# Kernel optimization log

Hardware: AMD Instinct MI355X
Metric: run time of the kernel (lower is better)

Reference implementation:

```python
"""Interleaved hybrid decoder trunk: 2 layers, short gated conv mixer / chunked causal spatial-gating mixer, each followed by a causal ConvFFN.

Inputs:
  x          (BATCH, SEQ, D_MODEL) float32 residual stream
  parameters stacked per mixer type (A: short-conv layers, B: spatial-gating layers) and per layer for the FFN.
Output:
  (BATCH, SEQ, D_MODEL) float32, after the final RMSNorm.
"""
import jax, jax.numpy as jnp
from jax import lax

D_MODEL = 2048
BATCH = 2
SEQ = 8192
DEPTH = 2

N_MIXERS = 2
CONV_WIDTH = 3
CHUNK = 128
SG_GROUPS = 8
SG_WIDTH = D_MODEL
D_FF = 5632
RMS_EPS = 1e-5
N_A = (DEPTH + 1) // 2
N_B = DEPTH // 2


def rmsnorm(x, g):
    xf = x.astype(jnp.float32)
    inv = lax.rsqrt(jnp.mean(xf * xf, axis=-1, keepdims=True) + RMS_EPS)
    return (xf * inv).astype(x.dtype) * g


def causal_dwconv3(x, w):
    """Depthwise causal conv over positions. x: (B,S,C), w: (3,C); y[t] = w0 x[t-2] + w1 x[t-1] + w2 x[t]."""
    s = x.shape[1]
    xp = jnp.pad(x, ((0, 0), (CONV_WIDTH - 1, 0), (0, 0)))
    return xp[:, :s] * w[0] + xp[:, 1:s + 1] * w[1] + xp[:, 2:s + 2] * w[2]


def short_conv_mixer(h, w_in, w_conv, w_out):
    """y = W_out( B * conv3( C * xs ) ), [B, C, xs] = W_in h."""
    bcx = jnp.einsum('bsd,de->bse', h, w_in)
    gb, gc, xs = jnp.split(bcx, 3, axis=-1)
    y = gb * causal_dwconv3(gc * xs, w_conv)
    return jnp.einsum('bsd,de->bse', y, w_out)


def spatial_gating_mixer(h, w_in, v_norm, w_s, b_s, w_out):
    """gMLP spatial gating inside 128-position chunks, causal (lower-triangular W_s per head group)."""
    bsz, s, _ = h.shape
    z = jax.nn.gelu(jnp.einsum('bsd,de->bse', h, w_in))
    u, v = jnp.split(z, 2, axis=-1)
    v = rmsnorm(v, v_norm)
    n_chunks = s // CHUNK
    vr = v.reshape(bsz, n_chunks, CHUNK, SG_GROUPS, SG_WIDTH // SG_GROUPS)
    mask = jnp.tril(jnp.ones((CHUNK, CHUNK), dtype=w_s.dtype))
    ws = w_s * mask
    mixed = jnp.einsum('hts,bnshc->bnthc', ws, vr) + b_s.T[None, None, :, :, None]
    gate = mixed.reshape(bsz, s, SG_WIDTH)
    return jnp.einsum('bsd,de->bse', u * gate, w_out)


def conv_ffn(h, w_up, conv_w, conv_b, w_down):
    """Gated MLP with a causal depthwise conv between up-projection and activation."""
    up = jnp.einsum('bsd,df->bsf', h, w_up)
    up = causal_dwconv3(up, conv_w) + conv_b
    g, a = jnp.split(up, 2, axis=-1)
    return jnp.einsum('bsf,fd->bsd', jax.nn.silu(g) * a, w_down)


def setup_inputs(seed: int = 0) -> dict:
    key = jax.random.key(seed)
    ks = jax.random.split(key, 20)
    f32 = jnp.float32
    D = D_MODEL
    def nrm(k, shape, scale):
        return jax.random.normal(k, shape, f32) * scale
    def gain(k, shape):
        return 1.0 + 0.02 * jax.random.normal(k, shape, f32)
    return {
        "x": nrm(ks[0], (BATCH, SEQ, D), 1.0),
        "a_norm": gain(ks[1], (N_A, D)),
        "a_in": nrm(ks[2], (N_A, D, 3 * D), D ** -0.5),
        "a_conv": nrm(ks[3], (N_A, CONV_WIDTH, D), CONV_WIDTH ** -0.5),
        "a_out": nrm(ks[4], (N_A, D, D), D ** -0.5),
        "b_norm": gain(ks[5], (N_B, D)),
        "b_in": nrm(ks[6], (N_B, D, 2 * SG_WIDTH), D ** -0.5),
        "b_vnorm": gain(ks[7], (N_B, SG_WIDTH)),
        "b_ws": nrm(ks[8], (N_B, SG_GROUPS, CHUNK, CHUNK), CHUNK ** -0.5),
        "b_bs": gain(ks[9], (N_B, SG_GROUPS, CHUNK)),
        "b_out": nrm(ks[10], (N_B, SG_WIDTH, D), SG_WIDTH ** -0.5),
        "f_norm": gain(ks[11], (DEPTH, D)),
        "f_up": nrm(ks[12], (DEPTH, D, 2 * D_FF), D ** -0.5),
        "f_conv_w": nrm(ks[13], (DEPTH, CONV_WIDTH, 2 * D_FF), CONV_WIDTH ** -0.5),
        "f_conv_b": nrm(ks[14], (DEPTH, 2 * D_FF), 0.01),
        "f_down": nrm(ks[15], (DEPTH, D_FF, D), D_FF ** -0.5),
        "final_norm": gain(ks[16], (D,)),
    }


def reference(x, a_norm, a_in, a_conv, a_out, b_norm, b_in, b_vnorm, b_ws, b_bs, b_out,
              f_norm, f_up, f_conv_w, f_conv_b, f_down, final_norm):
    for i in range(DEPTH):
        j = i // N_MIXERS
        if i % N_MIXERS == 0:
            h = rmsnorm(x, a_norm[j])
            x = x + short_conv_mixer(h, a_in[j], a_conv[j], a_out[j])
        else:
            h = rmsnorm(x, b_norm[j])
            x = x + spatial_gating_mixer(h, b_in[j], b_vnorm[j], b_ws[j], b_bs[j], b_out[j])
        h = rmsnorm(x, f_norm[i])
        x = x + conv_ffn(h, f_up[i], f_conv_w[i], f_conv_b[i], f_down[i])
    return rmsnorm(x, final_norm)
```

## Files before the change

kernel.hip:

```cpp
#include <hip/hip_runtime.h>
#include <hip/hip_cooperative_groups.h>
#include <cstdio>
namespace cg = cooperative_groups;

#define LAS __attribute__((address_space(3)))
typedef unsigned short bf16_t;
typedef short bf16x8 __attribute__((ext_vector_type(8)));
typedef float f32x4 __attribute__((ext_vector_type(4)));
typedef unsigned u32x4 __attribute__((ext_vector_type(4)));
typedef unsigned u32x2 __attribute__((ext_vector_type(2)));

constexpr int DM = 2048, SEQ = 8192, MROWS = 16384, DFF = 5632, NUP = 11264, NAIN = 6144, NBIN = 4096;
constexpr float RMS_EPS = 1e-5f;
constexpr size_t MiB = 1u << 20;
constexpr size_t OFF_SS = 0;
constexpr size_t OFF_BAR = 512 * 1024;
constexpr size_t OFF_W_AIN = 1 * MiB;
constexpr size_t OFF_W_AOUT = OFF_W_AIN + 24 * MiB;
constexpr size_t OFF_W_UP0 = OFF_W_AOUT + 8 * MiB;
constexpr size_t OFF_W_DN0 = OFF_W_UP0 + 44 * MiB;
constexpr size_t OFF_W_BIN = OFF_W_DN0 + 22 * MiB;
constexpr size_t OFF_W_BOUT = OFF_W_BIN + 16 * MiB;
constexpr size_t OFF_W_UP1 = OFF_W_BOUT + 8 * MiB;
constexpr size_t OFF_W_DN1 = OFF_W_UP1 + 44 * MiB;
constexpr size_t OFF_XB = OFF_W_DN1 + 22 * MiB;
constexpr size_t OFF_BIG = OFF_XB + 64 * MiB;
constexpr size_t OFF_HALO = OFF_BIG + 352 * MiB;
constexpr size_t WS_NEED = OFF_HALO + 22 * MiB;

constexpr int LDS_BYTES = 132096;

__device__ __forceinline__ unsigned cvt_pk_bf16(float lo, float hi) { unsigned r; asm volatile("v_cvt_pk_bf16_f32 %0, %1, %2" : "=v"(r) : "v"(lo), "v"(hi)); return r; }
__device__ __forceinline__ float bf_lo(unsigned w) { return __uint_as_float(w << 16); }
__device__ __forceinline__ float bf_hi(unsigned w) { return __uint_as_float(w & 0xffff0000u); }
__device__ __forceinline__ float wave_sum(float v) {
#pragma unroll
    for (int o = 1; o < 64; o <<= 1) v += __shfl_xor(v, o);
    return v;
}
__device__ __forceinline__ float fast_rcp(float x) { return __builtin_amdgcn_rcpf(x); }
__device__ __forceinline__ float gelu_tanh(float x) {
    const float u = 0.7978845608028654f * (x + 0.044715f * x * x * x);
    return x * fast_rcp(1.0f + __builtin_amdgcn_exp2f(-2.8853900817779268f * u));
}
__device__ __forceinline__ float silu(float x) { return x * fast_rcp(1.0f + __builtin_amdgcn_exp2f(-1.4426950408889634f * x)); }
__device__ __forceinline__ float inv_rms(float ss) { return 1.0f / sqrtf(ss * (1.0f / DM) + RMS_EPS); }


#define XB_TMO      128
#define XB_XCNT(j)  (256  + 64 * (j))
#define XB_XSUB(j)  (1280 + 64 * (j))
#define XB_XGEN(j)  (2304 + 64 * (j))
#define XB_TOP      3328
#define XB_TOPGEN   3392
#define XCD_BAR_WORDS 3456
#define XB_SPIN_CAP (1u << 22)
__device__ __forceinline__ unsigned xb_ld(unsigned* p)              { return __hip_atomic_load(p, __ATOMIC_RELAXED, __HIP_MEMORY_SCOPE_AGENT); }
__device__ __forceinline__ unsigned xb_add(unsigned* p, unsigned v) { return __hip_atomic_fetch_add(p, v, __ATOMIC_RELAXED, __HIP_MEMORY_SCOPE_AGENT); }
__device__ __forceinline__ unsigned xb_xcc_id() { return (unsigned)__builtin_amdgcn_s_getreg((3 << 11) | 20) & 0xFu; }
#define XB_SPIN(cond, bar) do { unsigned _sp = 0; while (cond) { __builtin_amdgcn_s_sleep(1); \
    if ((++_sp & 255u) == 0u) { if (xb_ld(&(bar)[XB_TMO])) break; if (_sp > XB_SPIN_CAP) { atomicAdd(&(bar)[XB_TMO], 1u); break; } } } } while (0)
struct XcdBarrier { unsigned* bar; unsigned x; volatile LAS unsigned* st; };
__device__ __forceinline__ XcdBarrier xcd_barrier_post(unsigned* bar, volatile LAS unsigned* st) {
    XcdBarrier b; b.bar = bar; b.x = xb_xcc_id(); b.st = st;
    if (threadIdx.x == 0) (void)xb_add(&bar[XB_XCNT(b.x)], 1u);
    return b;
}
__device__ __forceinline__ void xcd_barrier_complete(unsigned* bar, unsigned x, unsigned& nloc, unsigned& nx) {
    const unsigned G = gridDim.x * gridDim.y * gridDim.z;
    unsigned sum, cnt, mine, sp = 0u;
    for (;;) {
        sum = 0u; cnt = 0u; mine = 0u;
#pragma unroll
        for (unsigned j = 0; j < 16; ++j) { const unsigned c = xb_ld(&bar[XB_XCNT(j)]); sum += c; cnt += (c > 0u) ? 1u : 0u; mine = (j == x) ? c : mine; }
        if (sum == G) break;
        __builtin_amdgcn_s_sleep(1);
        if ((++sp & 255u) == 0u) { if (xb_ld(&bar[XB_TMO])) break; if (sp > XB_SPIN_CAP) { atomicAdd(&bar[XB_TMO], 1u); break; } }
    }
    nloc = mine > 0u ? mine : 1u; nx = cnt > 0u ? cnt : 1u;
}
__device__ __forceinline__ void xcd_barrier(const XcdBarrier& b) {
    asm volatile("s_waitcnt vmcnt(0)" ::: "memory");
    __syncthreads();
    if (threadIdx.x == 0) {
        unsigned* bar = b.bar;
        __builtin_amdgcn_s_waitcnt(0);
        unsigned nloc = b.st[0], nx = b.st[1];
        if (nloc == 0u) { xcd_barrier_complete(bar, b.x, nloc, nx); b.st[0] = nloc; b.st[1] = nx; }
        const unsigned old = xb_add(&bar[XB_XSUB(b.x)], 1u);
        const unsigned gen = old / nloc;
        if (old + 1u == (gen + 1u) * nloc) {
            __builtin_amdgcn_fence(__ATOMIC_RELEASE, "agent");
            asm volatile("s_waitcnt vmcnt(0)" ::: "memory");
            const unsigned og = xb_add(&bar[XB_TOP], 1u);
            const unsigned tg = og / nx;
            if (og + 1u == (tg + 1u) * nx) xb_add(&bar[XB_TOPGEN], 1u);
            else XB_SPIN(xb_ld(&bar[XB_TOPGEN]) == tg, bar);
            __builtin_amdgcn_fence(__ATOMIC_ACQUIRE, "agent");
            xb_add(&bar[XB_XGEN(b.x)], 1u);
            asm volatile("s_waitcnt vmcnt(0)" ::: "memory");
        } else {
            XB_SPIN(xb_ld(&bar[XB_XGEN(b.x)]) == gen, bar);
            __builtin_amdgcn_fence(__ATOMIC_ACQUIRE, "agent");
            asm volatile("s_waitcnt vmcnt(0)" ::: "memory");
        }
    }
    __syncthreads();
}

constexpr int BM = 256, BK = 64, HALF = 128, HTB = HALF * BK * 2, NXCD = 8, WGM = 8;
__device__ __forceinline__ int lds_byte(int r, int c) { const int st = (r >> 4) * 2 + (c >> 5), rr = r & 15, cc = c & 31, ob = rr * 64 + cc * 2; return st * 1024 + (ob ^ (((ob >> 9) & 1) << 5)); }
__device__ __forceinline__ void stage_rc(int b, int& R, int& C) { const int st = b / 1024, sb = b % 1024, swz = sb ^ (((sb >> 9) & 1) << 5); R = (st >> 1) * 16 + swz / 64; C = (st & 1) * 32 + (swz % 64) / 2; }
__device__ __forceinline__ int perm32(int rho) { const int n = rho >> 4, i = rho & 15; return 8 * (i >> 2) + 4 * n + (i & 3); }

struct Unit { int pm, pn; };
struct StaticOrder {
    int nM, nN, nwg, G, c;
    __device__ void init(int M, int N, int G_, int c_) { nM = M / BM; nN = N / BM; nwg = nM * nN; G = G_; c = c_; }
    __device__ bool next(int i, Unit& u) const {
        const long L = (long)i * G + c; if (L >= nwg) return false;
        int wgid = (int)L; { const int q = nwg / NXCD, r = nwg % NXCD, xcd = wgid % NXCD, off = wgid / NXCD; wgid = (xcd < r ? xcd * (q + 1) : r * (q + 1) + (xcd - r) * q) + off; }
        const int nig = WGM * nN, gid = wgid / nig, fm = gid * WGM, gsz = (nM - fm) < WGM ? (nM - fm) : WGM;
        u.pm = fm + ((wgid % nig) % gsz); u.pn = (wgid % nig) / gsz; return true;
    }
};

template <int MODE> struct Epi {
    bf16_t* O; int ldo; const float* ss_in; float* ss_out; const float* base; float* outf; bf16_t* xb; bf16_t* halo;
    __device__ __forceinline__ void operator()(const f32x4 (&acc)[2][2][4][2], const Unit& u, int wr, int wc, int fr, int fq) const {
        const int row0 = u.pm * BM + wr * 64 + fr, col0 = u.pn * BM + wc * 32 + 8 * fq;
#pragma unroll
        for (int ai = 0; ai < 2; ++ai)
#pragma unroll
            for (int m = 0; m < 4; ++m) {
                const int row = row0 + ai * HALF + m * 16;
                if (MODE != 3) {
                    const float inv = inv_rms(ss_in[row]);
                    float sq = 0.f;
#pragma unroll
                    for (int bj = 0; bj < 2; ++bj) {
                        f32x4 v0 = acc[ai][bj][m][0] * inv, v1 = acc[ai][bj][m][1] * inv;
                        if (MODE == 2) {
#pragma unroll
                            for (int j = 0; j < 4; ++j) { v0[j] = gelu_tanh(v0[j]); v1[j] = gelu_tanh(v1[j]); sq += v0[j] * v0[j] + v1[j] * v1[j]; }
                        }
                        u32x4 w; w.x = cvt_pk_bf16(v0[0], v0[1]); w.y = cvt_pk_bf16(v0[2], v0[3]); w.z = cvt_pk_bf16(v1[0], v1[1]); w.w = cvt_pk_bf16(v1[2], v1[3]);
                        *(u32x4*)(O + (size_t)row * ldo + col0 + bj * HALF) = w;
                        if (MODE == 1) { if ((m & 1) && fr >= 14) *(u32x4*)(halo + (size_t)((row >> 5) * 2 + (fr - 14)) * NUP + col0 + bj * HALF) = w; }
                    }
                    if (MODE == 2) {
                        if (u.pn >= 8) { sq += __shfl_xor(sq, 16); sq += __shfl_xor(sq, 32); if (fq == 0) atomicAdd(ss_out + row, sq); }
                    }
                } else {
                    float sq = 0.f;
#pragma unroll
                    for (int bj = 0; bj < 2; ++bj) {
                        const size_t off = (size_t)row * DM + col0 + bj * HALF;
                        const f32x4 b0 = *(const f32x4*)(base + off), b1 = *(const f32x4*)(base + off + 4);
                        const f32x4 v0 = acc[ai][bj][m][0] + b0, v1 = acc[ai][bj][m][1] + b1;
                        *(f32x4*)(outf + off) = v0; *(f32x4*)(outf + off + 4) = v1;
                        u32x4 w; w.x = cvt_pk_bf16(v0[0], v0[1]); w.y = cvt_pk_bf16(v0[2], v0[3]); w.z = cvt_pk_bf16(v1[0], v1[1]); w.w = cvt_pk_bf16(v1[2], v1[3]);
                        *(u32x4*)(xb + off) = w;
#pragma unroll
                        for (int j = 0; j < 4; ++j) sq += v0[j] * v0[j] + v1[j] * v1[j];
                    }
                    sq += __shfl_xor(sq, 16); sq += __shfl_xor(sq, 32);
                    if (fq == 0) atomicAdd(ss_out + row, sq);
                }
            }
    }
};

template <class EpiT>
__device__ __forceinline__ void gemm_phase(LAS unsigned char* lds, const bf16_t* A, int lda, const bf16_t* Bt, int Mg, int N, int K, const EpiT& E) {
    const int tid = threadIdx.x, wid = __builtin_amdgcn_readfirstlane(tid >> 6), lane = tid & 63, wr = wid >> 2, wc = wid & 3, fr = lane & 15, fq = lane >> 4;
    const int nt = K / BK;
    StaticOrder S; S.init(Mg, N, (int)gridDim.x, (int)blockIdx.x);
    unsigned voffA[2], voffB[2];
#pragma unroll
    for (int i = 0; i < 2; ++i) { int R, C; stage_rc(tid * 16 + i * 8192, R, C); const int Rb = (R & ~31) + perm32(R & 31);
        voffA[i] = (unsigned)(R * lda + C) * 2u; voffB[i] = (unsigned)(Rb * K + C) * 2u; }
    const size_t kstep = (size_t)(BK * 2);
    const size_t hstepA = (size_t)HALF * lda * 2, hstepB = (size_t)HALF * K * 2;
    const size_t tstepA = 2 * hstepA, tstepB = 2 * hstepB;
    const unsigned ldsw = (unsigned)wid * 1024u;
    const int aoff = lds_byte(wr * 64 + fr, fq * 8), boff = lds_byte(wc * 32 + fr, fq * 8);
#define PG8_SA(b, h) (((b) * 2 + (h)) * HTB)
#define PG8_SB(b, h) ((4 + (b) * 2 + (h)) * HTB)
#define PG8_STAGE(bufoff, gbase, voff) do { _Pragma("unroll") for (int _i = 0; _i < 2; ++_i) \
        __builtin_amdgcn_global_load_lds((const unsigned*)((const char*)(gbase) + (voff)[_i]), (LAS unsigned*)(lds + (bufoff) + ldsw + _i * 8192), 16, 0, 0); } while (0)
#define PG8_LDA(dst, b, h) do { _Pragma("unroll") for (int m = 0; m < 4; ++m) _Pragma("unroll") for (int k = 0; k < 2; ++k) dst[m][k] = *(const LAS bf16x8*)(lds + PG8_SA(b, h) + aoff + m * 2048 + k * 1024); } while (0)
#define PG8_LDB(dst, b, h) do { _Pragma("unroll") for (int n = 0; n < 2; ++n) _Pragma("unroll") for (int k = 0; k < 2; ++k) dst[n][k] = *(const LAS bf16x8*)(lds + PG8_SB(b, h) + boff + n * 2048 + k * 1024); } while (0)
#define PG8_MMA(ai, bj, At, Bt_) do { __builtin_amdgcn_s_setprio(1); _Pragma("unroll") for (int m = 0; m < 4; ++m) _Pragma("unroll") for (int n = 0; n < 2; ++n) _Pragma("unroll") for (int k = 0; k < 2; ++k) \
        acc[ai][bj][m][n] = __builtin_amdgcn_mfma_f32_16x16x32_bf16(Bt_[n][k], At[m][k], acc[ai][bj][m][n], 0, 0, 0); __builtin_amdgcn_s_setprio(0); } while (0)
#define PG8_WAIT_V(n) asm volatile("s_waitcnt vmcnt(" #n ")" ::: "memory")
#define PG8_WAIT_L(n) asm volatile("s_waitcnt lgkmcnt(" #n ")" ::: "memory")
#define PG8_BAR __builtin_amdgcn_s_barrier()
#define PG8_SCHED __builtin_amdgcn_sched_barrier(0)
    Unit cur, nxt; int ui = 0;
    if (!S.next(0, cur)) return;
    f32x4 acc[2][2][4][2];
#pragma unroll
    for (int a = 0; a < 2; ++a)
#pragma unroll
        for (int b = 0; b < 2; ++b)
#pragma unroll
            for (int m = 0; m < 4; ++m)
#pragma unroll
                for (int n = 0; n < 2; ++n) acc[a][b][m][n] = (f32x4){0.f, 0.f, 0.f, 0.f};
    bf16x8 At[4][2], B0[2][2], B1[2][2];
    const char* cA = (const char*)A + (size_t)cur.pm * tstepA; const char* cB = (const char*)Bt + (size_t)cur.pn * tstepB;
    PG8_STAGE(PG8_SB(0, 0), cB, voffB); PG8_STAGE(PG8_SA(0, 0), cA, voffA); PG8_STAGE(PG8_SB(0, 1), cB + hstepB, voffB); PG8_STAGE(PG8_SA(0, 1), cA + hstepA, voffA);
    if (wr == 1) PG8_BAR;
    PG8_WAIT_V(4); PG8_BAR;
    PG8_STAGE(PG8_SB(1, 0), cB + kstep, voffB); PG8_STAGE(PG8_SA(1, 0), cA + kstep, voffA); PG8_STAGE(PG8_SB(1, 1), cB + hstepB + kstep, voffB);
    PG8_WAIT_V(6); PG8_BAR;
    for (;;) {
// ... 18 lines not shown
            PG8_BAR; PG8_WAIT_L(0); PG8_MMA(0, 1, At, B1); PG8_BAR;
            PG8_LDA(At, 1, 1); PG8_STAGE(PG8_SA(1, 0), a3, voffA);
            PG8_BAR; PG8_WAIT_L(0); PG8_MMA(1, 0, At, B0); PG8_BAR; PG8_SCHED;
            PG8_STAGE(PG8_SB(1, 1), b3 + hstepB, voffB);
            PG8_WAIT_V(6); PG8_BAR; PG8_MMA(1, 1, At, B1); PG8_BAR;
        }
        E(acc, cur, wr, wc, fr, fq);
        if (!has_next) break;
#pragma unroll
        for (int a = 0; a < 2; ++a)
#pragma unroll
            for (int b = 0; b < 2; ++b)
#pragma unroll
                for (int m = 0; m < 4; ++m)
#pragma unroll
                    for (int n = 0; n < 2; ++n) acc[a][b][m][n] = (f32x4){0.f, 0.f, 0.f, 0.f};
        cur = nxt; cA = nA; cB = nB; ++ui;
    }
    PG8_WAIT_V(0);
    if (wr == 0) PG8_BAR;
    PG8_BAR;
#undef PG8_SA
#undef PG8_SB
#undef PG8_STAGE
#undef PG8_LDA
#undef PG8_LDB
#undef PG8_MMA
#undef PG8_WAIT_V
#undef PG8_WAIT_L
#undef PG8_BAR
#undef PG8_SCHED
}

__device__ __forceinline__ void p0_transpose_item(const float* W, int K, int N, bf16_t* WT, const float* gain, LAS float* scr, int item, int lane) {
    const int nblk = N / 32, kb = item / nblk, nb = item % nblk, k0 = 64 * kb, n0 = 32 * nb;
#pragma unroll
    for (int i = 0; i < 32; ++i) { const int kk = 2 * i + (lane >> 5); const float gk = gain ? gain[k0 + kk] : 1.0f; scr[kk * 33 + (lane & 31)] = W[(size_t)(k0 + kk) * N + n0 + (lane & 31)] * gk; }
    asm volatile("s_waitcnt lgkmcnt(0)" ::: "memory");
    const int c = lane & 7;
#pragma unroll
    for (int j = 0; j < 4; ++j) { const int n = (lane >> 3) + 8 * j; const LAS float* s = scr + (8 * c) * 33 + n;
        u32x4 o; o.x = cvt_pk_bf16(s[0 * 33], s[1 * 33]); o.y = cvt_pk_bf16(s[2 * 33], s[3 * 33]); o.z = cvt_pk_bf16(s[4 * 33], s[5 * 33]); o.w = cvt_pk_bf16(s[6 * 33], s[7 * 33]);
        *(u32x4*)(WT + (size_t)(n0 + n) * K + k0 + 8 * c) = o; }
    asm volatile("s_waitcnt lgkmcnt(0)" ::: "memory");
}

struct Params { const float* in[17]; float* out; unsigned char* ws; };

__device__ __forceinline__ void phase0(const Params& p, LAS unsigned char* lds, int gw, int NGW, int wave, int lane) {
    unsigned char* ws = p.ws;
    LAS float* scr = (LAS float*)(lds + wave * 16384);
    constexpr int I_AIN = (DM / 64) * (NAIN / 32), I_SQ = (DM / 64) * (DM / 32), I_UP = (DM / 64) * (NUP / 32), I_DN = (DFF / 64) * (DM / 32), I_BIN = (DM / 64) * (NBIN / 32);
    constexpr int NITEMS = I_AIN + 2 * I_SQ + 2 * I_UP + 2 * I_DN + I_BIN;
    for (int it = gw; it < NITEMS; it += NGW) {
        int r = it;
        if (r < I_AIN) { p0_transpose_item(p.in[2], DM, NAIN, (bf16_t*)(ws + OFF_W_AIN), p.in[1], scr, r, lane); continue; } r -= I_AIN;
        if (r < I_SQ) { p0_transpose_item(p.in[4], DM, DM, (bf16_t*)(ws + OFF_W_AOUT), nullptr, scr, r, lane); continue; } r -= I_SQ;
        if (r < I_UP) { p0_transpose_item(p.in[12], DM, NUP, (bf16_t*)(ws + OFF_W_UP0), p.in[11], scr, r, lane); continue; } r -= I_UP;
        if (r < I_DN) { p0_transpose_item(p.in[15], DFF, DM, (bf16_t*)(ws + OFF_W_DN0), nullptr, scr, r, lane); continue; } r -= I_DN;
        if (r < I_BIN) { p0_transpose_item(p.in[6], DM, NBIN, (bf16_t*)(ws + OFF_W_BIN), p.in[5], scr, r, lane); continue; } r -= I_BIN;
        if (r < I_SQ) { p0_transpose_item(p.in[10], DM, DM, (bf16_t*)(ws + OFF_W_BOUT), nullptr, scr, r, lane); continue; } r -= I_SQ;
        if (r < I_UP) { p0_transpose_item(p.in[12] + (size_t)DM * NUP, DM, NUP, (bf16_t*)(ws + OFF_W_UP1), p.in[11] + DM, scr, r, lane); continue; } r -= I_UP;
        p0_transpose_item(p.in[15] + (size_t)DFF * DM, DFF, DM, (bf16_t*)(ws + OFF_W_DN1), nullptr, scr, r, lane);
    }
    float* ss = (float*)(ws + OFF_SS);
    bf16_t* xb = (bf16_t*)(ws + OFF_XB);
    for (int m = gw; m < MROWS; m += NGW) {
        const f32x4* xr = (const f32x4*)(p.in[0] + (size_t)m * DM) + lane;
        f32x4 v[8]; float s = 0.f;
#pragma unroll
        for (int j = 0; j < 8; ++j) { v[j] = xr[64 * j]; s += (v[j][0] * v[j][0] + v[j][1] * v[j][1]) + (v[j][2] * v[j][2] + v[j][3] * v[j][3]); }
        s = wave_sum(s);
        u32x2* o = (u32x2*)(xb + (size_t)m * DM) + lane;
#pragma unroll
        for (int j = 0; j < 8; ++j) { u32x2 w; w.x = cvt_pk_bf16(v[j][0], v[j][1]); w.y = cvt_pk_bf16(v[j][2], v[j][3]); o[64 * j] = w; }
        if (lane == 0) ss[m] = s;
    }
    if (gw < 8) { unsigned* bw = (unsigned*)(ws + OFF_BAR); for (int i = gw * 64 + lane; i < 3456; i += 512) bw[i] = 0u; }
    for (int i = gw * 64 + lane; i < 5 * MROWS; i += NGW * 64) ss[MROWS + i] = 0.f;
}

__device__ __forceinline__ void phase_mixA(bf16_t* bcx, const float* cw, int gw, int NGW, int lane) {
    for (int it = gw; it < (MROWS / 32) * 4; it += NGW) {
        const int seg = it >> 2, cb = it & 3, t0 = seg * 32, j = cb * 512 + lane * 8;
        float w0[8], w1[8], w2[8], pm2[8], pm1[8];
#pragma unroll
        for (int q = 0; q < 2; ++q) { const f32x4 a = *(const f32x4*)(cw + j + 4 * q), b = *(const f32x4*)(cw + DM + j + 4 * q), c = *(const f32x4*)(cw + 2 * DM + j + 4 * q);
#pragma unroll
            for (int e = 0; e < 4; ++e) { w0[4 * q + e] = a[e]; w1[4 * q + e] = b[e]; w2[4 * q + e] = c[e]; } }
        if ((t0 & (SEQ - 1)) == 0) {
#pragma unroll
            for (int e = 0; e < 8; ++e) { pm2[e] = 0.f; pm1[e] = 0.f; }
        } else {
            const bf16_t* r2 = bcx + (size_t)(t0 - 2) * NAIN + j; const bf16_t* r1 = bcx + (size_t)(t0 - 1) * NAIN + j;
            const u32x4 c2 = *(const u32x4*)(r2 + DM), x2 = *(const u32x4*)(r2 + 2 * DM), c1 = *(const u32x4*)(r1 + DM), x1 = *(const u32x4*)(r1 + 2 * DM);
#pragma unroll
            for (int e = 0; e < 4; ++e) { pm2[2 * e] = bf_lo(c2[e]) * bf_lo(x2[e]); pm2[2 * e + 1] = bf_hi(c2[e]) * bf_hi(x2[e]); pm1[2 * e] = bf_lo(c1[e]) * bf_lo(x1[e]); pm1[2 * e + 1] = bf_hi(c1[e]) * bf_hi(x1[e]); }
        }
#pragma unroll 4
        for (int r = 0; r < 32; ++r) {
            bf16_t* rp = bcx + (size_t)(t0 + r) * NAIN + j;
            const u32x4 gb = *(const u32x4*)rp, gc = *(const u32x4*)(rp + DM), xs = *(const u32x4*)(rp + 2 * DM);
            float y[8];
#pragma unroll
            for (int e = 0; e < 4; ++e) {
                const float p0 = bf_lo(gc[e]) * bf_lo(xs[e]), p1 = bf_hi(gc[e]) * bf_hi(xs[e]);
                y[2 * e] = bf_lo(gb[e]) * (w0[2 * e] * pm2[2 * e] + w1[2 * e] * pm1[2 * e] + w2[2 * e] * p0);
                y[2 * e + 1] = bf_hi(gb[e]) * (w0[2 * e + 1] * pm2[2 * e + 1] + w1[2 * e + 1] * pm1[2 * e + 1] + w2[2 * e + 1] * p1);
                pm2[2 * e] = pm1[2 * e]; pm2[2 * e + 1] = pm1[2 * e + 1]; pm1[2 * e] = p0; pm1[2 * e + 1] = p1;
            }
            u32x4 w; w.x = cvt_pk_bf16(y[0], y[1]); w.y = cvt_pk_bf16(y[2], y[3]); w.z = cvt_pk_bf16(y[4], y[5]); w.w = cvt_pk_bf16(y[6], y[7]);
            *(u32x4*)rp = w;
        }
    }
}

__device__ __forceinline__ void phase_ffn_act(bf16_t* up, const bf16_t* halo, const float* cw, const float* cbias, int gw, int NGW, int lane) {
    for (int it = gw; it < (MROWS / 32) * 11; it += NGW) {
        const int seg = it / 11, cb = it - seg * 11, t0 = seg * 32, j = cb * 512 + lane * 8;
        float wg0[8], wg1[8], wg2[8], wa0[8], wa1[8], wa2[8], bg[8], ba[8], g2[8], g1[8], a2[8], a1[8];
#pragma unroll
        for (int q = 0; q < 2; ++q) {
            const f32x4 x0 = *(const f32x4*)(cw + j + 4 * q), x1 = *(const f32x4*)(cw + NUP + j + 4 * q), x2 = *(const f32x4*)(cw + 2 * NUP + j + 4 * q);
            const f32x4 y0 = *(const f32x4*)(cw + DFF + j + 4 * q), y1 = *(const f32x4*)(cw + NUP + DFF + j + 4 * q), y2 = *(const f32x4*)(cw + 2 * NUP + DFF + j + 4 * q);
            const f32x4 b0 = *(const f32x4*)(cbias + j + 4 * q), b1 = *(const f32x4*)(cbias + DFF + j + 4 * q);
#pragma unroll
            for (int e = 0; e < 4; ++e) { wg0[4 * q + e] = x0[e]; wg1[4 * q + e] = x1[e]; wg2[4 * q + e] = x2[e]; wa0[4 * q + e] = y0[e]; wa1[4 * q + e] = y1[e]; wa2[4 * q + e] = y2[e]; bg[4 * q + e] = b0[e]; ba[4 * q + e] = b1[e]; }
        }
        if ((t0 & (SEQ - 1)) == 0) {
#pragma unroll
            for (int e = 0; e < 8; ++e) { g2[e] = 0.f; g1[e] = 0.f; a2[e] = 0.f; a1[e] = 0.f; }
        } else {
            const bf16_t* h2 = halo + (size_t)((seg - 1) * 2) * NUP + j; const bf16_t* h1 = h2 + NUP;
            const u32x4 G2 = *(const u32x4*)h2, A2 = *(const u32x4*)(h2 + DFF), G1 = *(const u32x4*)h1, A1 = *(const u32x4*)(h1 + DFF);
#pragma unroll
            for (int e = 0; e < 4; ++e) { g2[2 * e] = bf_lo(G2[e]); g2[2 * e + 1] = bf_hi(G2[e]); a2[2 * e] = bf_lo(A2[e]); a2[2 * e + 1] = bf_hi(A2[e]);
                g1[2 * e] = bf_lo(G1[e]); g1[2 * e + 1] = bf_hi(G1[e]); a1[2 * e] = bf_lo(A1[e]); a1[2 * e + 1] = bf_hi(A1[e]); }
        }
#pragma unroll 4
        for (int r = 0; r < 32; ++r) {
            bf16_t* rp = up + (size_t)(t0 + r) * NUP + j;
            const u32x4 Gv = *(const u32x4*)rp, Av = *(const u32x4*)(rp + DFF);
            float y[8];
#pragma unroll
            for (int e = 0; e < 8; ++e) {
                const float gcur = (e & 1) ? bf_hi(Gv[e >> 1]) : bf_lo(Gv[e >> 1]);
                const float acur = (e & 1) ? bf_hi(Av[e >> 1]) : bf_lo(Av[e >> 1]);
                const float cgv = wg0[e] * g2[e] + wg1[e] * g1[e] + wg2[e] * gcur + bg[e];
                const float cav = wa0[e] * a2[e] + wa1[e] * a1[e] + wa2[e] * acur + ba[e];
                y[e] = silu(cgv) * cav;
                g2[e] = g1[e]; g1[e] = gcur; a2[e] = a1[e]; a1[e] = acur;
            }
            u32x4 w; w.x = cvt_pk_bf16(y[0], y[1]); w.y = cvt_pk_bf16(y[2], y[3]); w.z = cvt_pk_bf16(y[4], y[5]); w.w = cvt_pk_bf16(y[6], y[7]);
            *(u32x4*)rp = w;
        }
    }
}

__device__ __forceinline__ void phase_sg(LAS unsigned char* lds, bf16_t* z, const float* wsp, const float* bs, const float* gv, const float* ssv) {
    constexpr int LP = 136;
    LAS bf16_t* As = (LAS bf16_t*)lds;
    LAS bf16_t* Vt = (LAS bf16_t*)(lds + 128 * LP * 2);
    const int tid = threadIdx.x, wid = tid >> 6, lane = tid & 63, fr = lane & 15, fq = lane >> 4, tb = wid >> 2, cb = wid & 3;
    for (int it = blockIdx.x; it < (MROWS / 128) * 8; it += gridDim.x) {
        const int n = it >> 3, h = it & 7, r0 = n * 128, c0 = h * 256;
        {
            const int s4 = (tid & 31) * 4; float iv[4];
#pragma unroll
            for (int i = 0; i < 4; ++i) iv[i] = inv_rms(ssv[r0 + s4 + i]);
#pragma unroll
            for (int i2 = 0; i2 < 8; ++i2) { const int t = (tid >> 5) + i2 * 16; const f32x4 w = *(const f32x4*)(wsp + (size_t)(h * 128 + t) * 128 + s4);
                float a[4];
#pragma unroll
                for (int i = 0; i < 4; ++i) a[i] = (s4 + i <= t) ? w[i] * iv[i] : 0.f;
                u32x2 o; o.x = cvt_pk_bf16(a[0], a[1]); o.y = cvt_pk_bf16(a[2], a[3]);
                *(LAS u32x2*)(As + t * LP + s4) = o; }
        }
#pragma unroll
        for (int i2 = 0; i2 < 8; ++i2) {
            const int q = i2 * 512 + tid, s = q & 127, cc = q >> 7;
            const u32x4 v = *(const u32x4*)(z + (size_t)(r0 + s) * NBIN + DM + c0 + cc * 8);
#pragma unroll
            for (int i = 0; i < 4; ++i) { Vt[(cc * 8 + 2 * i) * LP + s] = (bf16_t)(v[i] & 0xffffu); Vt[(cc * 8 + 2 * i + 1) * LP + s] = (bf16_t)(v[i] >> 16); }
        }
// ... 24 lines not shown
                const f32x4 g = *(const f32x4*)(gv + c0 + c);
                bf16_t* up = z + (size_t)(r0 + t) * NBIN + c0 + c;
                const u32x2 uu = *(const u32x2*)up;
                const float o0 = bf_lo(uu.x) * (g[0] * acc[mi][ni][0] + bias), o1 = bf_hi(uu.x) * (g[1] * acc[mi][ni][1] + bias);
                const float o2 = bf_lo(uu.y) * (g[2] * acc[mi][ni][2] + bias), o3 = bf_hi(uu.y) * (g[3] * acc[mi][ni][3] + bias);
                u32x2 o; o.x = cvt_pk_bf16(o0, o1); o.y = cvt_pk_bf16(o2, o3);
                *(u32x2*)up = o;
            }
        }
        __syncthreads();
    }
}

__device__ __forceinline__ void phase_final(float* out, const float* ss, const float* g, int gw, int NGW, int lane) {
    for (int m = gw; m < MROWS; m += NGW) {
        const float inv = inv_rms(ss[m]);
        f32x4* xr = (f32x4*)(out + (size_t)m * DM) + lane; const f32x4* gr = (const f32x4*)g + lane;
#pragma unroll
        for (int j = 0; j < 8; ++j) { const f32x4 v = xr[64 * j]; const f32x4 gg = gr[64 * j]; xr[64 * j] = (v * inv) * gg; }
    }
}

__global__ void __launch_bounds__(512, 2) fwd_megakernel(Params p) {
    extern __shared__ __attribute__((aligned(16))) unsigned char lds_raw[];
    LAS unsigned char* lds = (LAS unsigned char*)lds_raw;
    cg::grid_group grid = cg::this_grid();
    const int tid = threadIdx.x, lane = tid & 63, wave = __builtin_amdgcn_readfirstlane(tid >> 6);
    const int gw = blockIdx.x * 8 + wave, NGW = gridDim.x * 8;
    unsigned char* ws = p.ws;
    float* ss = (float*)(ws + OFF_SS);
    float *ss0 = ss, *ss1 = ss + MROWS, *ss2 = ss + 2 * MROWS, *ssv = ss + 3 * MROWS, *ss3 = ss + 4 * MROWS, *ss4 = ss + 5 * MROWS;
    bf16_t* xb = (bf16_t*)(ws + OFF_XB);
    bf16_t* big = (bf16_t*)(ws + OFF_BIG);
    bf16_t* halo = (bf16_t*)(ws + OFF_HALO);
    float* out = p.out;

    volatile LAS unsigned* bst = (volatile LAS unsigned*)(lds + 131072);
    if (tid < 2) bst[tid] = 0u;
    phase0(p, lds, gw, NGW, wave, lane);
    grid.sync();
    const XcdBarrier xbar = xcd_barrier_post((unsigned*)(ws + OFF_BAR), bst);
#define GSYNC() xcd_barrier(xbar)
    { Epi<0> E{big, NAIN, ss0, nullptr, nullptr, nullptr, nullptr, nullptr};
      gemm_phase(lds, xb, DM, (const bf16_t*)(ws + OFF_W_AIN), MROWS, NAIN, DM, E); }
    GSYNC();
    phase_mixA(big, p.in[3], gw, NGW, lane);
    GSYNC();
    { Epi<3> E{nullptr, 0, nullptr, ss1, p.in[0], out, xb, nullptr};
      gemm_phase(lds, big, NAIN, (const bf16_t*)(ws + OFF_W_AOUT), MROWS, DM, DM, E); }
    GSYNC();
    { Epi<1> E{big, NUP, ss1, nullptr, nullptr, nullptr, nullptr, halo};
      gemm_phase(lds, xb, DM, (const bf16_t*)(ws + OFF_W_UP0), MROWS, NUP, DM, E); }
    GSYNC();
    phase_ffn_act(big, halo, p.in[13], p.in[14], gw, NGW, lane);
    GSYNC();
    { Epi<3> E{nullptr, 0, nullptr, ss2, out, out, xb, nullptr};
      gemm_phase(lds, big, NUP, (const bf16_t*)(ws + OFF_W_DN0), MROWS, DM, DFF, E); }
    GSYNC();
    { Epi<2> E{big, NBIN, ss2, ssv, nullptr, nullptr, nullptr, nullptr};
      gemm_phase(lds, xb, DM, (const bf16_t*)(ws + OFF_W_BIN), MROWS, NBIN, DM, E); }
    GSYNC();
    phase_sg(lds, big, p.in[8], p.in[9], p.in[7], ssv);
    GSYNC();
    { Epi<3> E{nullptr, 0, nullptr, ss3, out, out, xb, nullptr};
      gemm_phase(lds, big, NBIN, (const bf16_t*)(ws + OFF_W_BOUT), MROWS, DM, DM, E); }
    GSYNC();
    { Epi<1> E{big, NUP, ss3, nullptr, nullptr, nullptr, nullptr, halo};
      gemm_phase(lds, xb, DM, (const bf16_t*)(ws + OFF_W_UP1), MROWS, NUP, DM, E); }
    GSYNC();
    phase_ffn_act(big, halo, p.in[13] + 3 * NUP, p.in[14] + NUP, gw, NGW, lane);
    GSYNC();
    { Epi<3> E{nullptr, 0, nullptr, ss4, out, out, xb, nullptr};
      gemm_phase(lds, big, NUP, (const bf16_t*)(ws + OFF_W_DN1), MROWS, DM, DFF, E); }
    GSYNC();
    phase_final(out, ss4, p.in[16], gw, NGW, lane);
}

extern "C" void kernel_launch(void* const* d_in, const int* in_sizes, int n_in, void* d_out, int out_size, void* d_ws, size_t ws_size, hipStream_t stream) {
    static int grid_blocks = 0;
    if (grid_blocks == 0) {
        if (n_in != 17 || out_size != MROWS * DM || ws_size < WS_NEED) { fprintf(stderr, "kernel_launch: unexpected problem (n_in %d out %d ws %zu need %zu)\n", n_in, out_size, ws_size, (size_t)WS_NEED); grid_blocks = -1; return; }
        int dev = 0, cus = 0, per_cu = 0;
        hipGetDevice(&dev);
        hipDeviceGetAttribute(&cus, hipDeviceAttributeMultiprocessorCount, dev);
        if (hipFuncSetAttribute((const void*)fwd_megakernel, hipFuncAttributeMaxDynamicSharedMemorySize, LDS_BYTES) != hipSuccess) { fprintf(stderr, "kernel_launch: hipFuncSetAttribute failed\n"); grid_blocks = -1; return; }
        if (hipOccupancyMaxActiveBlocksPerMultiprocessor(&per_cu, (const void*)fwd_megakernel, 512, LDS_BYTES) != hipSuccess || per_cu < 1) { fprintf(stderr, "kernel_launch: occupancy query gave %d\n", per_cu); per_cu = 1; }
        (void)hipGetLastError();
        grid_blocks = cus * per_cu;
    }
    if (grid_blocks < 0) return;
    Params p{};
    for (int i = 0; i < 17; ++i) p.in[i] = (const float*)d_in[i];
    p.out = (float*)d_out; p.ws = (unsigned char*)d_ws;
    void* args[] = {&p};
    hipError_t e = hipLaunchCooperativeKernel((const void*)fwd_megakernel, dim3(grid_blocks), dim3(512), args, LDS_BYTES, stream);
    if (e != hipSuccess) fprintf(stderr, "cooperative launch failed: %s (grid %d)\n", hipGetErrorString(e), grid_blocks);
}
```

Baseline: 3.850 ms.

## Fuse FFN causal conv and SiLU gating into up-projection GEMM epilogue

The FFN up-projection GEMM now loads gate and value columns into the same tile by remapping B rows. Its epilogue applies RMS scaling, the causal depthwise conv (using DPP lane rotations), SiLU gating, and writes only the DFF-wide activation. A small fix-up phase recomputes the first two rows of each 128-row chunk from fp32 side buffers. This removes the full 11264-wide bf16 round trip and the separate activation pass, and halves the down-projection's A stride. The change also rewrites the weight transpose to go through registers instead of LDS, uses the rsq intrinsic, and lowers the WGM grouping to 4. It adds an extra barrier-separated fix-up phase and more epilogue register pressure.

```diff
diff --git a/kernel.hip b/kernel.hip
--- a/kernel.hip
+++ b/kernel.hip
@@ -25,8 +25,8 @@
 constexpr size_t OFF_W_DN1 = OFF_W_UP1 + 44 * MiB;
 constexpr size_t OFF_XB = OFF_W_DN1 + 22 * MiB;
 constexpr size_t OFF_BIG = OFF_XB + 64 * MiB;
-constexpr size_t OFF_HALO = OFF_BIG + 352 * MiB;
-constexpr size_t WS_NEED = OFF_HALO + 22 * MiB;
+constexpr size_t OFF_SIDE = OFF_BIG + 192 * MiB;
+constexpr size_t WS_NEED = OFF_SIDE + 22 * MiB;
 
 constexpr int LDS_BYTES = 132096;
 
@@ -44,7 +44,7 @@
     return x * fast_rcp(1.0f + __builtin_amdgcn_exp2f(-2.8853900817779268f * u));
 }
 __device__ __forceinline__ float silu(float x) { return x * fast_rcp(1.0f + __builtin_amdgcn_exp2f(-1.4426950408889634f * x)); }
-__device__ __forceinline__ float inv_rms(float ss) { return 1.0f / sqrtf(ss * (1.0f / DM) + RMS_EPS); }
+__device__ __forceinline__ float inv_rms(float ss) { return __builtin_amdgcn_rsqf(ss * (1.0f / DM) + RMS_EPS); }
 
 
 #define XB_TMO      128
@@ -108,7 +108,7 @@
     __syncthreads();
 }
 
-constexpr int BM = 256, BK = 64, HALF = 128, HTB = HALF * BK * 2, NXCD = 8, WGM = 8;
+constexpr int BM = 256, BK = 64, HALF = 128, HTB = HALF * BK * 2, NXCD = 8, WGM = 4;
 __device__ __forceinline__ int lds_byte(int r, int c) { const int st = (r >> 4) * 2 + (c >> 5), rr = r & 15, cc = c & 31, ob = rr * 64 + cc * 2; return st * 1024 + (ob ^ (((ob >> 9) & 1) << 5)); }
 __device__ __forceinline__ void stage_rc(int b, int& R, int& C) { const int st = b / 1024, sb = b % 1024, swz = sb ^ (((sb >> 9) & 1) << 5); R = (st >> 1) * 16 + swz / 64; C = (st & 1) * 32 + (swz % 64) / 2; }
 __device__ __forceinline__ int perm32(int rho) { const int n = rho >> 4, i = rho & 15; return 8 * (i >> 2) + 4 * n + (i & 3); }
@@ -146,7 +146,6 @@
                         }
                         u32x4 w; w.x = cvt_pk_bf16(v0[0], v0[1]); w.y = cvt_pk_bf16(v0[2], v0[3]); w.z = cvt_pk_bf16(v1[0], v1[1]); w.w = cvt_pk_bf16(v1[2], v1[3]);
                         *(u32x4*)(O + (size_t)row * ldo + col0 + bj * HALF) = w;
-                        if (MODE == 1) { if ((m & 1) && fr >= 14) *(u32x4*)(halo + (size_t)((row >> 5) * 2 + (fr - 14)) * NUP + col0 + bj * HALF) = w; }
                     }
                     if (MODE == 2) {
                         if (u.pn >= 8) { sq += __shfl_xor(sq, 16); sq += __shfl_xor(sq, 32); if (fq == 0) atomicAdd(ss_out + row, sq); }
@@ -171,7 +170,66 @@
     }
 };
 
-template <class EpiT>
+
+__device__ __forceinline__ float dpp_ror1(float v) { return __int_as_float(__builtin_amdgcn_update_dpp(0, __float_as_int(v), 0x121, 0xf, 0xf, false)); }
+__device__ __forceinline__ float dpp_ror2(float v) { return __int_as_float(__builtin_amdgcn_update_dpp(0, __float_as_int(v), 0x122, 0xf, 0xf, false)); }
+struct EpiFfn {
+    bf16_t* act; const float* ss_in; const float* cw; const float* cb; float* side;
+    __device__ __forceinline__ void operator()(const f32x4 (&acc)[2][2][4][2], const Unit& u, int wr, int wc, int fr, int fq) const {
+        const int rbase = u.pm * BM + wr * 128 + fr, jg0 = u.pn * 128 + wc * 32 + 8 * fq, chunk = u.pm * 2 + wr;
+        u32x2 P0[8];
+#pragma unroll
+        for (int n = 0; n < 2; ++n) {
+            const int jg = jg0 + 4 * n;
+            const f32x4 w0g = *(const f32x4*)(cw + jg), w1g = *(const f32x4*)(cw + NUP + jg), w2g = *(const f32x4*)(cw + 2 * NUP + jg), bg = *(const f32x4*)(cb + jg);
+            const f32x4 w0a = *(const f32x4*)(cw + DFF + jg), w1a = *(const f32x4*)(cw + NUP + DFF + jg), w2a = *(const f32x4*)(cw + 2 * NUP + DFF + jg), ba = *(const f32x4*)(cb + DFF + jg);
+            f32x4 pg = {0.f, 0.f, 0.f, 0.f}, pa = pg;
+#pragma unroll
+            for (int k = 0; k < 8; ++k) {
+                const int ai = k >> 2, m = k & 3;
+                const float inv = inv_rms(ss_in[rbase + k * 16]);
+                const f32x4 ug = acc[ai][0][m][n] * inv, ua = acc[ai][1][m][n] * inv;
+                if (k == 0) { if (fr < 2) { float* sp = side + (size_t)(chunk * 4 + fr) * NUP + jg; *(f32x4*)sp = ug; *(f32x4*)(sp + DFF) = ua; } }
+                if (k == 7) { if (fr >= 14) { float* sp = side + (size_t)(chunk * 4 + fr - 12) * NUP + jg; *(f32x4*)sp = ug; *(f32x4*)(sp + DFF) = ua; } }
+                float o[4];
+#pragma unroll
+                for (int e = 0; e < 4; ++e) {
+                    const float p1g = dpp_ror1(fr == 15 ? pg[e] : ug[e]), p2g = dpp_ror2(fr >= 14 ? pg[e] : ug[e]);
+                    const float p1a = dpp_ror1(fr == 15 ? pa[e] : ua[e]), p2a = dpp_ror2(fr >= 14 ? pa[e] : ua[e]);
+                    const float cgv = w0g[e] * p2g + w1g[e] * p1g + w2g[e] * ug[e] + bg[e];
+                    const float cav = w0a[e] * p2a + w1a[e] * p1a + w2a[e] * ua[e] + ba[e];
+                    o[e] = silu(cgv) * cav;
+                }
+                u32x2 pk; pk.x = cvt_pk_bf16(o[0], o[1]); pk.y = cvt_pk_bf16(o[2], o[3]);
+                if (n == 0) P0[k] = pk;
+                else if (k > 0 || fr >= 2) { u32x4 w; w.x = P0[k].x; w.y = P0[k].y; w.z = pk.x; w.w = pk.y; *(u32x4*)(act + (size_t)(rbase + k * 16) * DFF + jg0) = w; }
+                pg = ug; pa = ua;
+                asm volatile("" ::: "memory");
+            }
+        }
+    }
+};
+__device__ __forceinline__ void phase_ffn_fix(bf16_t* act, const float* side, const float* cw, const float* cb, int gtid, int NT) {
+    for (int it = gtid; it < 128 * (DFF / 4); it += NT) {
+        const int c = it / (DFF / 4), j = (it - c * (DFF / 4)) * 4;
+        const float* s = side + (size_t)(c * 4) * NUP + j;
+        const f32x4 g0 = *(const f32x4*)s, g1 = *(const f32x4*)(s + NUP), a0 = *(const f32x4*)(s + DFF), a1 = *(const f32x4*)(s + NUP + DFF);
+        f32x4 gA = {0.f, 0.f, 0.f, 0.f}, gB = gA, aA = gA, aB = gA;
+        if (c & 63) { const float* sp = s - 2 * NUP; gA = *(const f32x4*)sp; gB = *(const f32x4*)(sp + NUP); aA = *(const f32x4*)(sp + DFF); aB = *(const f32x4*)(sp + NUP + DFF); }
+        const f32x4 w0g = *(const f32x4*)(cw + j), w1g = *(const f32x4*)(cw + NUP + j), w2g = *(const f32x4*)(cw + 2 * NUP + j), bg = *(const f32x4*)(cb + j);
+        const f32x4 w0a = *(const f32x4*)(cw + DFF + j), w1a = *(const f32x4*)(cw + NUP + DFF + j), w2a = *(const f32x4*)(cw + 2 * NUP + DFF + j), ba = *(const f32x4*)(cb + DFF + j);
+        float o0[4], o1[4];
+#pragma unroll
+        for (int e = 0; e < 4; ++e) {
+            o0[e] = silu(w0g[e] * gA[e] + w1g[e] * gB[e] + w2g[e] * g0[e] + bg[e]) * (w0a[e] * aA[e] + w1a[e] * aB[e] + w2a[e] * a0[e] + ba[e]);
+            o1[e] = silu(w0g[e] * gB[e] + w1g[e] * g0[e] + w2g[e] * g1[e] + bg[e]) * (w0a[e] * aB[e] + w1a[e] * a0[e] + w2a[e] * a1[e] + ba[e]);
+        }
+        u32x2 p0, p1; p0.x = cvt_pk_bf16(o0[0], o0[1]); p0.y = cvt_pk_bf16(o0[2], o0[3]); p1.x = cvt_pk_bf16(o1[0], o1[1]); p1.y = cvt_pk_bf16(o1[2], o1[3]);
+        *(u32x2*)(act + (size_t)(c * 128) * DFF + j) = p0; *(u32x2*)(act + (size_t)(c * 128 + 1) * DFF + j) = p1;
+    }
+}
+
+template <class EpiT, bool FFN = false>
 __device__ __forceinline__ void gemm_phase(LAS unsigned char* lds, const bf16_t* A, int lda, const bf16_t* Bt, int Mg, int N, int K, const EpiT& E) {
     const int tid = threadIdx.x, wid = __builtin_amdgcn_readfirstlane(tid >> 6), lane = tid & 63, wr = wid >> 2, wc = wid & 3, fr = lane & 15, fq = lane >> 4;
     const int nt = K / BK;
@@ -179,10 +237,11 @@
     unsigned voffA[2], voffB[2];
 #pragma unroll
     for (int i = 0; i < 2; ++i) { int R, C; stage_rc(tid * 16 + i * 8192, R, C); const int Rb = (R & ~31) + perm32(R & 31);
-        voffA[i] = (unsigned)(R * lda + C) * 2u; voffB[i] = (unsigned)(Rb * K + C) * 2u; }
+        const int Ra = FFN ? ((R >> 6) * 128 + (R & 63)) : R;
+        voffA[i] = (unsigned)(Ra * lda + C) * 2u; voffB[i] = (unsigned)(Rb * K + C) * 2u; }
     const size_t kstep = (size_t)(BK * 2);
-    const size_t hstepA = (size_t)HALF * lda * 2, hstepB = (size_t)HALF * K * 2;
-    const size_t tstepA = 2 * hstepA, tstepB = 2 * hstepB;
+    const size_t hstepA = (size_t)(FFN ? 64 : HALF) * lda * 2, hstepB = (size_t)(FFN ? DFF : HALF) * K * 2;
+    const size_t tstepA = (size_t)BM * lda * 2, tstepB = (size_t)(FFN ? HALF : BM) * K * 2;
     const unsigned ldsw = (unsigned)wid * 1024u;
     const int aoff = lds_byte(wr * 64 + fr, fq * 8), boff = lds_byte(wc * 32 + fr, fq * 8);
 #define PG8_SA(b, h) (((b) * 2 + (h)) * HTB)
@@ -267,36 +326,40 @@
 #undef PG8_SCHED
 }
 
-__device__ __forceinline__ void p0_transpose_item(const float* W, int K, int N, bf16_t* WT, const float* gain, LAS float* scr, int item, int lane) {
-    const int nblk = N / 32, kb = item / nblk, nb = item % nblk, k0 = 64 * kb, n0 = 32 * nb;
-#pragma unroll
-    for (int i = 0; i < 32; ++i) { const int kk = 2 * i + (lane >> 5); const float gk = gain ? gain[k0 + kk] : 1.0f; scr[kk * 33 + (lane & 31)] = W[(size_t)(k0 + kk) * N + n0 + (lane & 31)] * gk; }
-    asm volatile("s_waitcnt lgkmcnt(0)" ::: "memory");
-    const int c = lane & 7;
-#pragma unroll
-    for (int j = 0; j < 4; ++j) { const int n = (lane >> 3) + 8 * j; const LAS float* s = scr + (8 * c) * 33 + n;
-        u32x4 o; o.x = cvt_pk_bf16(s[0 * 33], s[1 * 33]); o.y = cvt_pk_bf16(s[2 * 33], s[3 * 33]); o.z = cvt_pk_bf16(s[4 * 33], s[5 * 33]); o.w = cvt_pk_bf16(s[6 * 33], s[7 * 33]);
-        *(u32x4*)(WT + (size_t)(n0 + n) * K + k0 + 8 * c) = o; }
-    asm volatile("s_waitcnt lgkmcnt(0)" ::: "memory");
+__device__ __forceinline__ void p0_transpose_item(const float* W, int K, int N, bf16_t* WT, const float* gain, int item, int lane) {
+    const int nblk = N / 64, kb = item / nblk, nb = item - kb * nblk, k0 = 64 * kb, n0 = 64 * nb;
+    const float* src = W + (size_t)k0 * N + n0 + lane;
+    float v[64];
+#pragma unroll
+    for (int i = 0; i < 64; ++i) v[i] = src[(size_t)i * N];
+    if (gain) {
+#pragma unroll
+        for (int i = 0; i < 64; ++i) v[i] *= gain[k0 + i];
+    }
+    bf16_t* dst = WT + (size_t)(n0 + lane) * K + k0;
+#pragma unroll
+    for (int c = 0; c < 8; ++c) {
+        u32x4 o; o.x = cvt_pk_bf16(v[8 * c], v[8 * c + 1]); o.y = cvt_pk_bf16(v[8 * c + 2], v[8 * c + 3]); o.z = cvt_pk_bf16(v[8 * c + 4], v[8 * c + 5]); o.w = cvt_pk_bf16(v[8 * c + 6], v[8 * c + 7]);
+        *(u32x4*)(dst + 8 * c) = o;
+    }
 }
 
 struct Params { const float* in[17]; float* out; unsigned char* ws; };
 
 __device__ __forceinline__ void phase0(const Params& p, LAS unsigned char* lds, int gw, int NGW, int wave, int lane) {
     unsigned char* ws = p.ws;
-    LAS float* scr = (LAS float*)(lds + wave * 16384);
-    constexpr int I_AIN = (DM / 64) * (NAIN / 32), I_SQ = (DM / 64) * (DM / 32), I_UP = (DM / 64) * (NUP / 32), I_DN = (DFF / 64) * (DM / 32), I_BIN = (DM / 64) * (NBIN / 32);
+    constexpr int I_AIN = (DM / 64) * (NAIN / 64), I_SQ = (DM / 64) * (DM / 64), I_UP = (DM / 64) * (NUP / 64), I_DN = (DFF / 64) * (DM / 64), I_BIN = (DM / 64) * (NBIN / 64);
     constexpr int NITEMS = I_AIN + 2 * I_SQ + 2 * I_UP + 2 * I_DN + I_BIN;
     for (int it = gw; it < NITEMS; it += NGW) {
         int r = it;
-        if (r < I_AIN) { p0_transpose_item(p.in[2], DM, NAIN, (bf16_t*)(ws + OFF_W_AIN), p.in[1], scr, r, lane); continue; } r -= I_AIN;
-        if (r < I_SQ) { p0_transpose_item(p.in[4], DM, DM, (bf16_t*)(ws + OFF_W_AOUT), nullptr, scr, r, lane); continue; } r -= I_SQ;
-        if (r < I_UP) { p0_transpose_item(p.in[12], DM, NUP, (bf16_t*)(ws + OFF_W_UP0), p.in[11], scr, r, lane); continue; } r -= I_UP;
-        if (r < I_DN) { p0_transpose_item(p.in[15], DFF, DM, (bf16_t*)(ws + OFF_W_DN0), nullptr, scr, r, lane); continue; } r -= I_DN;
-        if (r < I_BIN) { p0_transpose_item(p.in[6], DM, NBIN, (bf16_t*)(ws + OFF_W_BIN), p.in[5], scr, r, lane); continue; } r -= I_BIN;
-        if (r < I_SQ) { p0_transpose_item(p.in[10], DM, DM, (bf16_t*)(ws + OFF_W_BOUT), nullptr, scr, r, lane); continue; } r -= I_SQ;
-        if (r < I_UP) { p0_transpose_item(p.in[12] + (size_t)DM * NUP, DM, NUP, (bf16_t*)(ws + OFF_W_UP1), p.in[11] + DM, scr, r, lane); continue; } r -= I_UP;
-        p0_transpose_item(p.in[15] + (size_t)DFF * DM, DFF, DM, (bf16_t*)(ws + OFF_W_DN1), nullptr, scr, r, lane);
+        if (r < I_AIN) { p0_transpose_item(p.in[2], DM, NAIN, (bf16_t*)(ws + OFF_W_AIN), p.in[1], r, lane); continue; } r -= I_AIN;
+        if (r < I_SQ) { p0_transpose_item(p.in[4], DM, DM, (bf16_t*)(ws + OFF_W_AOUT), nullptr, r, lane); continue; } r -= I_SQ;
+        if (r < I_UP) { p0_transpose_item(p.in[12], DM, NUP, (bf16_t*)(ws + OFF_W_UP0), p.in[11], r, lane); continue; } r -= I_UP;
+        if (r < I_DN) { p0_transpose_item(p.in[15], DFF, DM, (bf16_t*)(ws + OFF_W_DN0), nullptr, r, lane); continue; } r -= I_DN;
+        if (r < I_BIN) { p0_transpose_item(p.in[6], DM, NBIN, (bf16_t*)(ws + OFF_W_BIN), p.in[5], r, lane); continue; } r -= I_BIN;
+        if (r < I_SQ) { p0_transpose_item(p.in[10], DM, DM, (bf16_t*)(ws + OFF_W_BOUT), nullptr, r, lane); continue; } r -= I_SQ;
+        if (r < I_UP) { p0_transpose_item(p.in[12] + (size_t)DM * NUP, DM, NUP, (bf16_t*)(ws + OFF_W_UP1), p.in[11] + DM, r, lane); continue; } r -= I_UP;
+        p0_transpose_item(p.in[15] + (size_t)DFF * DM, DFF, DM, (bf16_t*)(ws + OFF_W_DN1), nullptr, r, lane);
     }
     float* ss = (float*)(ws + OFF_SS);
     bf16_t* xb = (bf16_t*)(ws + OFF_XB);
@@ -343,48 +406,6 @@
                 y[2 * e] = bf_lo(gb[e]) * (w0[2 * e] * pm2[2 * e] + w1[2 * e] * pm1[2 * e] + w2[2 * e] * p0);
                 y[2 * e + 1] = bf_hi(gb[e]) * (w0[2 * e + 1] * pm2[2 * e + 1] + w1[2 * e + 1] * pm1[2 * e + 1] + w2[2 * e + 1] * p1);
                 pm2[2 * e] = pm1[2 * e]; pm2[2 * e + 1] = pm1[2 * e + 1]; pm1[2 * e] = p0; pm1[2 * e + 1] = p1;
-            }
-            u32x4 w; w.x = cvt_pk_bf16(y[0], y[1]); w.y = cvt_pk_bf16(y[2], y[3]); w.z = cvt_pk_bf16(y[4], y[5]); w.w = cvt_pk_bf16(y[6], y[7]);
-            *(u32x4*)rp = w;
-        }
-    }
-}
-
-__device__ __forceinline__ void phase_ffn_act(bf16_t* up, const bf16_t* halo, const float* cw, const float* cbias, int gw, int NGW, int lane) {
-    for (int it = gw; it < (MROWS / 32) * 11; it += NGW) {
-        const int seg = it / 11, cb = it - seg * 11, t0 = seg * 32, j = cb * 512 + lane * 8;
-        float wg0[8], wg1[8], wg2[8], wa0[8], wa1[8], wa2[8], bg[8], ba[8], g2[8], g1[8], a2[8], a1[8];
-#pragma unroll
-        for (int q = 0; q < 2; ++q) {
-            const f32x4 x0 = *(const f32x4*)(cw + j + 4 * q), x1 = *(const f32x4*)(cw + NUP + j + 4 * q), x2 = *(const f32x4*)(cw + 2 * NUP + j + 4 * q);
-            const f32x4 y0 = *(const f32x4*)(cw + DFF + j + 4 * q), y1 = *(const f32x4*)(cw + NUP + DFF + j + 4 * q), y2 = *(const f32x4*)(cw + 2 * NUP + DFF + j + 4 * q);
-            const f32x4 b0 = *(const f32x4*)(cbias + j + 4 * q), b1 = *(const f32x4*)(cbias + DFF + j + 4 * q);
-#pragma unroll
-            for (int e = 0; e < 4; ++e) { wg0[4 * q + e] = x0[e]; wg1[4 * q + e] = x1[e]; wg2[4 * q + e] = x2[e]; wa0[4 * q + e] = y0[e]; wa1[4 * q + e] = y1[e]; wa2[4 * q + e] = y2[e]; bg[4 * q + e] = b0[e]; ba[4 * q + e] = b1[e]; }
-        }
-        if ((t0 & (SEQ - 1)) == 0) {
-#pragma unroll
-            for (int e = 0; e < 8; ++e) { g2[e] = 0.f; g1[e] = 0.f; a2[e] = 0.f; a1[e] = 0.f; }
-        } else {
-            const bf16_t* h2 = halo + (size_t)((seg - 1) * 2) * NUP + j; const bf16_t* h1 = h2 + NUP;
-            const u32x4 G2 = *(const u32x4*)h2, A2 = *(const u32x4*)(h2 + DFF), G1 = *(const u32x4*)h1, A1 = *(const u32x4*)(h1 + DFF);
-#pragma unroll
-            for (int e = 0; e < 4; ++e) { g2[2 * e] = bf_lo(G2[e]); g2[2 * e + 1] = bf_hi(G2[e]); a2[2 * e] = bf_lo(A2[e]); a2[2 * e + 1] = bf_hi(A2[e]);
-                g1[2 * e] = bf_lo(G1[e]); g1[2 * e + 1] = bf_hi(G1[e]); a1[2 * e] = bf_lo(A1[e]); a1[2 * e + 1] = bf_hi(A1[e]); }
-        }
-#pragma unroll 4
-        for (int r = 0; r < 32; ++r) {
-            bf16_t* rp = up + (size_t)(t0 + r) * NUP + j;
-            const u32x4 Gv = *(const u32x4*)rp, Av = *(const u32x4*)(rp + DFF);
-            float y[8];
-#pragma unroll
-            for (int e = 0; e < 8; ++e) {
-                const float gcur = (e & 1) ? bf_hi(Gv[e >> 1]) : bf_lo(Gv[e >> 1]);
-                const float acur = (e & 1) ? bf_hi(Av[e >> 1]) : bf_lo(Av[e >> 1]);
-                const float cgv = wg0[e] * g2[e] + wg1[e] * g1[e] + wg2[e] * gcur + bg[e];
-                const float cav = wa0[e] * a2[e] + wa1[e] * a1[e] + wa2[e] * acur + ba[e];
-                y[e] = silu(cgv) * cav;
-                g2[e] = g1[e]; g1[e] = gcur; a2[e] = a1[e]; a1[e] = acur;
             }
             u32x4 w; w.x = cvt_pk_bf16(y[0], y[1]); w.y = cvt_pk_bf16(y[2], y[3]); w.z = cvt_pk_bf16(y[4], y[5]); w.w = cvt_pk_bf16(y[6], y[7]);
             *(u32x4*)rp = w;
@@ -475,7 +496,7 @@
     float *ss0 = ss, *ss1 = ss + MROWS, *ss2 = ss + 2 * MROWS, *ssv = ss + 3 * MROWS, *ss3 = ss + 4 * MROWS, *ss4 = ss + 5 * MROWS;
     bf16_t* xb = (bf16_t*)(ws + OFF_XB);
     bf16_t* big = (bf16_t*)(ws + OFF_BIG);
-    bf16_t* halo = (bf16_t*)(ws + OFF_HALO);
+    float* side = (float*)(ws + OFF_SIDE);
     float* out = p.out;
 
     volatile LAS unsigned* bst = (volatile LAS unsigned*)(lds + 131072);
@@ -492,13 +513,13 @@
     { Epi<3> E{nullptr, 0, nullptr, ss1, p.in[0], out, xb, nullptr};
       gemm_phase(lds, big, NAIN, (const bf16_t*)(ws + OFF_W_AOUT), MROWS, DM, DM, E); }
     GSYNC();
-    { Epi<1> E{big, NUP, ss1, nullptr, nullptr, nullptr, nullptr, halo};
-      gemm_phase(lds, xb, DM, (const bf16_t*)(ws + OFF_W_UP0), MROWS, NUP, DM, E); }
-    GSYNC();
-    phase_ffn_act(big, halo, p.in[13], p.in[14], gw, NGW, lane);
+    { EpiFfn E{big, ss1, p.in[13], p.in[14], side};
+      gemm_phase<EpiFfn, true>(lds, xb, DM, (const bf16_t*)(ws + OFF_W_UP0), MROWS, NUP, DM, E); }
+    GSYNC();
+    phase_ffn_fix(big, side, p.in[13], p.in[14], blockIdx.x * 512 + tid, gridDim.x * 512);
     GSYNC();
     { Epi<3> E{nullptr, 0, nullptr, ss2, out, out, xb, nullptr};
-      gemm_phase(lds, big, NUP, (const bf16_t*)(ws + OFF_W_DN0), MROWS, DM, DFF, E); }
+      gemm_phase(lds, big, DFF, (const bf16_t*)(ws + OFF_W_DN0), MROWS, DM, DFF, E); }
     GSYNC();
     { Epi<2> E{big, NBIN, ss2, ssv, nullptr, nullptr, nullptr, nullptr};
       gemm_phase(lds, xb, DM, (const bf16_t*)(ws + OFF_W_BIN), MROWS, NBIN, DM, E); }
@@ -508,13 +529,13 @@
     { Epi<3> E{nullptr, 0, nullptr, ss3, out, out, xb, nullptr};
       gemm_phase(lds, big, NBIN, (const bf16_t*)(ws + OFF_W_BOUT), MROWS, DM, DM, E); }
     GSYNC();
-    { Epi<1> E{big, NUP, ss3, nullptr, nullptr, nullptr, nullptr, halo};
-      gemm_phase(lds, xb, DM, (const bf16_t*)(ws + OFF_W_UP1), MROWS, NUP, DM, E); }
-    GSYNC();
-    phase_ffn_act(big, halo, p.in[13] + 3 * NUP, p.in[14] + NUP, gw, NGW, lane);
+    { EpiFfn E{big, ss3, p.in[13] + 3 * NUP, p.in[14] + NUP, side};
+      gemm_phase<EpiFfn, true>(lds, xb, DM, (const bf16_t*)(ws + OFF_W_UP1), MROWS, NUP, DM, E); }
+    GSYNC();
+    phase_ffn_fix(big, side, p.in[13] + 3 * NUP, p.in[14] + NUP, blockIdx.x * 512 + tid, gridDim.x * 512);
     GSYNC();
     { Epi<3> E{nullptr, 0, nullptr, ss4, out, out, xb, nullptr};
-      gemm_phase(lds, big, NUP, (const bf16_t*)(ws + OFF_W_DN1), MROWS, DM, DFF, E); }
+      gemm_phase(lds, big, DFF, (const bf16_t*)(ws + OFF_W_DN1), MROWS, DM, DFF, E); }
     GSYNC();
     phase_final(out, ss4, p.in[16], gw, NGW, lane);
 }
```

Measured after the change: 3.516 ms. 1.1x faster.
